# Performance work log

Hardware: AMD Instinct MI355X
Metric: run time of the kernel (lower is better)

Reference implementation:

```python
"""Hybrid streaming encoder trunk, one inference step (DEPTH layers) for two request groups.

Each layer (sandwich RMSNorm around both sub-layers):
  h  = RMSNorm_pre_mix(x)
  z  = h @ w_in                       # ONE combined projection, columns split as
                                      # [v_pool | B | C | u]  (512 | 512 | 512 | 512)
  head group A (4 channel groups x 128): multi-scale trailing mean pooling (windows
      2,4,8,16, cumulative-sum form) minus the token, per-group linear map, per-channel scale
  head group B (8 heads x 64): y = B * dwconv3_causal(C * u)
  each group output -> per-head RMSNorm; concat -> ONE output projection w_out
  x  = x + RMSNorm_post_mix(mix)
  h  = RMSNorm_pre_ffn(x)
  f  = w_down( silu(g) * v ),  [g | v] = dwconv3_causal(h @ w_up)
  x  = x + RMSNorm_post_ffn(f)
final RMSNorm on the trunk output.

Inputs:
  x_prompt        (BATCH, SEQ, D_MODEL)        first frames of new streams, positions 0..SEQ-1
  x_sample        (DEC_BATCH, DEC_SEQ, D_MODEL) next frames, positions PAST_LEN..PAST_LEN+DEC_SEQ-1
  state_pool      (DEPTH, DEC_BATCH, 15, 512)    last 15 pooling-input rows (v_pool)
  state_conv      (DEPTH, DEC_BATCH, 2, 512)     last 2 short-conv input rows (C*u)
  state_ffn_conv  (DEPTH, DEC_BATCH, 2, 2*D_FF)  last 2 up-projected FFN rows
  weights (leading DEPTH axis except g_final).

Output tuple:
  (y_prompt        (BATCH, SEQ, D_MODEL),
   y_sample        (DEC_BATCH, DEC_SEQ, D_MODEL),
   new_pool_prompt (DEPTH, BATCH, 15, 512),
   new_conv_prompt (DEPTH, BATCH, 2, 512),
   new_ffn_prompt  (DEPTH, BATCH, 2, 2*D_FF),
   new_pool_sample (DEPTH, DEC_BATCH, 15, 512),
   new_conv_sample (DEPTH, DEC_BATCH, 2, 512),
   new_ffn_sample  (DEPTH, DEC_BATCH, 2, 2*D_FF))
"""
import jax, jax.numpy as jnp
from jax import lax

D_MODEL = 1024
BATCH = 8
SEQ = 2048
DEPTH = 4
DEC_BATCH = 8
DEC_SEQ = 64
PAST_LEN = 1024

D_MIX = D_MODEL
D_POOL = D_MIX // 2
D_CONV = D_MIX - D_POOL
POOL_WINDOWS = (2, 4, 8, 16)
N_POOL_GROUPS = len(POOL_WINDOWS)
POOL_GROUP = D_POOL // N_POOL_GROUPS
POOL_STATE = max(POOL_WINDOWS) - 1
N_CONV_HEADS = 8
CONV_WIDTH = 3
D_FF = ((8 * D_MODEL // 3 + 127) // 128) * 128
D_IN = D_POOL + 3 * D_CONV
EPS = 1e-6


def rmsnorm(x, g):
    xf = x.astype(jnp.float32)
    y = xf * lax.rsqrt(jnp.mean(xf * xf, axis=-1, keepdims=True) + EPS)
    return (y * g.astype(jnp.float32)).astype(x.dtype)


def head_rmsnorm(x, n_heads, g):
    b, t, c = x.shape
    xf = x.astype(jnp.float32).reshape(b, t, n_heads, c // n_heads)
    y = xf * lax.rsqrt(jnp.mean(xf * xf, axis=-1, keepdims=True) + EPS)
    return (y.reshape(b, t, c) * g.astype(jnp.float32)).astype(x.dtype)


def causal_dwconv(x, buf, w):
    t = x.shape[1]
    xp = jnp.concatenate([buf.astype(x.dtype), x], axis=1)
    y = sum(w[k] * xp[:, k:k + t] for k in range(CONV_WIDTH))
    return y, xp[:, -(CONV_WIDTH - 1):]


def multiscale_pool(v, buf, offset):
    b, t, c = v.shape
    L = POOL_STATE
    xp = jnp.concatenate([buf.astype(v.dtype), v], axis=1)
    cs = jnp.cumsum(xp.astype(jnp.float32), axis=1)
    cs0 = jnp.concatenate([jnp.zeros((b, 1, c), jnp.float32), cs], axis=1)
    pos = offset + jnp.arange(t)
    means = []
    for gi, w in enumerate(POOL_WINDOWS):
        sl = slice(gi * POOL_GROUP, (gi + 1) * POOL_GROUP)
        s = cs0[:, L + 1:L + 1 + t, sl] - cs0[:, L + 1 - w:L + 1 - w + t, sl]
        cnt = jnp.minimum(pos + 1, w).astype(jnp.float32)[None, :, None]
        means.append(s / cnt)
    mean = jnp.concatenate(means, axis=-1)
    out = (mean - v.astype(jnp.float32)).astype(v.dtype)
    return out, xp[:, -L:]


def layer(x, pool_buf, conv_buf, ffn_buf, offset, w_in, pool_mix, pool_scale, conv_w,
          g_pool_out, g_conv_out, w_out, g_pre_mix, g_post_mix, g_pre_ffn, g_post_ffn,
          w_up, ffn_conv_w, w_down):
    b, t, _ = x.shape
    h = rmsnorm(x, g_pre_mix)
    z = h @ w_in
    v = z[..., :D_POOL]
    gb = z[..., D_POOL:D_POOL + D_CONV]
    gc = z[..., D_POOL + D_CONV:D_POOL + 2 * D_CONV]
    u = z[..., D_POOL + 2 * D_CONV:]
    pooled, new_pool = multiscale_pool(v, pool_buf, offset)
    ya = jnp.einsum('btgc,gcd->btgd', pooled.reshape(b, t, N_POOL_GROUPS, POOL_GROUP),
                    pool_mix).reshape(b, t, D_POOL) * pool_scale
    conv_out, new_conv = causal_dwconv(gc * u, conv_buf, conv_w)
    yb = gb * conv_out
    mix = jnp.concatenate([head_rmsnorm(ya, N_POOL_GROUPS, g_pool_out),
                           head_rmsnorm(yb, N_CONV_HEADS, g_conv_out)], axis=-1) @ w_out
    x = x + rmsnorm(mix, g_post_mix)
    h = rmsnorm(x, g_pre_ffn)
    up, new_ffn = causal_dwconv(h @ w_up, ffn_buf, ffn_conv_w)
    f = (jax.nn.silu(up[..., :D_FF]) * up[..., D_FF:]) @ w_down
    x = x + rmsnorm(f, g_post_ffn)
    return x, new_pool, new_conv, new_ffn


def setup_inputs(seed: int = 0) -> dict:
    key = jax.random.key(seed)
    ks = jax.random.split(key, 24)
    f32 = jnp.float32

    def nrm(k, shape, scale):
        return jax.random.normal(k, shape, f32) * scale

    def gain(k, shape):
        return 1.0 + 0.02 * jax.random.normal(k, shape, f32)

    return {
        "x_prompt": nrm(ks[0], (BATCH, SEQ, D_MODEL), 1.0),
        "x_sample": nrm(ks[1], (DEC_BATCH, DEC_SEQ, D_MODEL), 1.0),
        "state_pool": nrm(ks[2], (DEPTH, DEC_BATCH, POOL_STATE, D_POOL), 1.0),
        "state_conv": nrm(ks[3], (DEPTH, DEC_BATCH, CONV_WIDTH - 1, D_CONV), 1.0),
        "state_ffn_conv": nrm(ks[4], (DEPTH, DEC_BATCH, CONV_WIDTH - 1, 2 * D_FF), 1.0),
        "w_in": nrm(ks[5], (DEPTH, D_MODEL, D_IN), D_MODEL ** -0.5),
        "pool_mix": nrm(ks[6], (DEPTH, N_POOL_GROUPS, POOL_GROUP, POOL_GROUP), POOL_GROUP ** -0.5),
        "pool_scale": gain(ks[7], (DEPTH, D_POOL)),
        "conv_w": nrm(ks[8], (DEPTH, CONV_WIDTH, D_CONV), CONV_WIDTH ** -0.5),
        "g_pool_out": gain(ks[9], (DEPTH, D_POOL)),
        "g_conv_out": gain(ks[10], (DEPTH, D_CONV)),
        "w_out": nrm(ks[11], (DEPTH, D_MIX, D_MODEL), D_MIX ** -0.5),
        "g_pre_mix": gain(ks[12], (DEPTH, D_MODEL)),
        "g_post_mix": gain(ks[13], (DEPTH, D_MODEL)),
        "g_pre_ffn": gain(ks[14], (DEPTH, D_MODEL)),
        "g_post_ffn": gain(ks[15], (DEPTH, D_MODEL)),
        "w_up": nrm(ks[16], (DEPTH, D_MODEL, 2 * D_FF), D_MODEL ** -0.5),
        "ffn_conv_w": nrm(ks[17], (DEPTH, CONV_WIDTH, 2 * D_FF), CONV_WIDTH ** -0.5),
        "w_down": nrm(ks[18], (DEPTH, D_FF, D_MODEL), D_FF ** -0.5),
        "g_final": gain(ks[19], (D_MODEL,)),
    }


def reference(x_prompt, x_sample, state_pool, state_conv, state_ffn_conv, w_in, pool_mix,
              pool_scale, conv_w, g_pool_out, g_conv_out, w_out, g_pre_mix, g_post_mix,
              g_pre_ffn, g_post_ffn, w_up, ffn_conv_w, w_down, g_final):
    bp = x_prompt.shape[0]
    dt = x_prompt.dtype
    xp, xs = x_prompt, x_sample
    pool_p, conv_p, ffn_p, pool_s, conv_s, ffn_s = [], [], [], [], [], []
    for l in range(DEPTH):
        weights = (w_in[l], pool_mix[l], pool_scale[l], conv_w[l], g_pool_out[l], g_conv_out[l],
                   w_out[l], g_pre_mix[l], g_post_mix[l], g_pre_ffn[l], g_post_ffn[l],
                   w_up[l], ffn_conv_w[l], w_down[l])
        xp, a, c, f = layer(xp,
                            jnp.zeros((bp, POOL_STATE, D_POOL), dt),
                            jnp.zeros((bp, CONV_WIDTH - 1, D_CONV), dt),
                            jnp.zeros((bp, CONV_WIDTH - 1, 2 * D_FF), dt),
                            0, *weights)
        pool_p.append(a); conv_p.append(c); ffn_p.append(f)
        xs, a, c, f = layer(xs, state_pool[l], state_conv[l], state_ffn_conv[l],
                            PAST_LEN, *weights)
        pool_s.append(a); conv_s.append(c); ffn_s.append(f)
    y_prompt = rmsnorm(xp, g_final)
    y_sample = rmsnorm(xs, g_final)
    return (y_prompt, y_sample,
            jnp.stack(pool_p), jnp.stack(conv_p), jnp.stack(ffn_p),
            jnp.stack(pool_s), jnp.stack(conv_s), jnp.stack(ffn_s))
```

## Files before the change

### kernel.hip

```cpp
#include <hip/hip_runtime.h>
#include <hip/hip_cooperative_groups.h>
#include <cstdio>
#include <cstdint>
namespace cg = cooperative_groups;

namespace pg8 {
#define PG8_LAS __attribute__((address_space(3)))
typedef unsigned short bf16_t;
typedef short bf16x8 __attribute__((ext_vector_type(8)));
typedef float f32x4 __attribute__((ext_vector_type(4)));
typedef unsigned u32x4 __attribute__((ext_vector_type(4)));
constexpr int BM = 256, BK = 64, HALF = 128, HTB = HALF * BK * 2  , STAGE_BYTES = 8 * HTB, NXCD = 8, WGM = 8;

__host__ __device__ __forceinline__ int lds_byte(int r, int c) { const int st = (r >> 4) * 2 + (c >> 5), rr = r & 15, cc = c & 31, ob = rr * 64 + cc * 2; return st * 1024 + (ob ^ (((ob >> 9) & 1) << 5)); }
__host__ __device__ __forceinline__ void stage_rc(int b, int& R, int& C) { const int st = b / 1024, sb = b % 1024, swz = sb ^ (((sb >> 9) & 1) << 5); R = (st >> 1) * 16 + swz / 64; C = (st & 1) * 32 + (swz % 64) / 2; }
__host__ __device__ __forceinline__ int perm32(int rho) { const int n = rho >> 4, i = rho & 15; return 8 * (i >> 2) + 4 * n + (i & 3); }

__device__ __forceinline__ int lane_id_asm() { int l; asm volatile("v_mbcnt_lo_u32_b32 %0, -1, 0\n\tv_mbcnt_hi_u32_b32 %0, -1, %0" : "=v"(l)); return l; }
struct Unit { int pm, pn, ks, k0, nt; };
struct Gemm { const bf16_t* A; const bf16_t* Bt; int ld; };

struct MixedOrder {
    int nN, nP, nS, ntF, ntS, nwg, G, c;
    __host__ __device__ __forceinline__ void init(int N, int ntFull, int nSplit, int G_, int c_) { nN = N / BM; nP = 64 * nN; nS = nSplit; ntF = ntFull; ntS = nSplit ? ntFull / nSplit : 0; nwg = nP + 2 * nN * nS;   G = G_; c = c_; }
    __host__ __device__ __forceinline__ bool next(int i, Unit& u) const {
        const long L = (long)i * G + c; if (L >= nwg) return false;
        int wgid = (int)L;
        if (wgid < nP) {
            { const int q = nP / NXCD, xcd = wgid % NXCD, off = wgid / NXCD; wgid = xcd * q + off; }
            const int nig = WGM * nN, gid = wgid / nig, fm = gid * WGM;
            u.pm = fm + ((wgid % nig) % WGM); u.pn = (wgid % nig) / WGM; u.ks = 0; u.k0 = 0; u.nt = ntF;
        } else {
            wgid -= nP; u.ks = wgid % nS; const int t = wgid / nS; u.pm = 64 + t / nN; u.pn = t % nN; u.k0 = u.ks * ntS; u.nt = ntS;
        }
        return true;
    }
    __device__ __forceinline__ void a_ready(const Unit&) const {}
    __device__ __forceinline__ void done(const Unit&) const {}
};

struct SampleOrder {
    int nN, ntF, c;
    __host__ __device__ __forceinline__ void init(int N, int ntFull, int c_) { nN = N / BM; ntF = ntFull; c = c_; }
    __host__ __device__ __forceinline__ bool next(int i, Unit& u) const { if (i != 0 || c >= 2 * nN) return false; u.pm = 64 + c / nN; u.pn = c % nN; u.ks = 0; u.k0 = 0; u.nt = ntF; return true; }
    __device__ __forceinline__ void a_ready(const Unit&) const {}
    __device__ __forceinline__ void done(const Unit&) const {}
};
__device__ __forceinline__ unsigned cvt_pk_bf16(float lo, float hi) { unsigned r; asm volatile("v_cvt_pk_bf16_f32 %0, %1, %2" : "=v"(r) : "v"(lo), "v"(hi)); return r; }

struct EpiStore {
    static constexpr bool PERM = true, AFTER_DRAIN = false;
    bf16_t* O; int ldc; float* PART; const float* rs;
    __device__ __forceinline__ void operator()(const f32x4 (&acc)[2][2][4][2], const Unit& u, int wr, int wc, int fr, int fq) const {
        const int row0 = u.pm * BM + wr * 64 + fr, col0 = u.pn * BM + wc * 32 + 8 * fq;
        if (PART != nullptr && u.pm >= 64) {
            float* base = PART + (size_t)u.ks * 512 * ldc;
#pragma unroll
            for (int ai = 0; ai < 2; ++ai)
#pragma unroll
                for (int m = 0; m < 4; ++m) { float* rowp = base + (size_t)(row0 - 16384 + ai * HALF + m * 16) * ldc + col0;
#pragma unroll
                    for (int bj = 0; bj < 2; ++bj) { *(f32x4*)(rowp + bj * HALF) = acc[ai][bj][m][0]; *(f32x4*)(rowp + bj * HALF + 4) = acc[ai][bj][m][1]; } }
            return;
        }
#pragma unroll
        for (int ai = 0; ai < 2; ++ai)
#pragma unroll
            for (int m = 0; m < 4; ++m) { bf16_t* rowp = O + (size_t)(row0 + ai * HALF + m * 16) * ldc + col0; const float r = rs ? rs[row0 + ai * HALF + m * 16] : 1.0f;
#pragma unroll
                for (int bj = 0; bj < 2; ++bj) { const f32x4 v0 = acc[ai][bj][m][0] * r, v1 = acc[ai][bj][m][1] * r;
                    u32x4 w; w.x = cvt_pk_bf16(v0[0], v0[1]); w.y = cvt_pk_bf16(v0[2], v0[3]); w.z = cvt_pk_bf16(v1[0], v1[1]); w.w = cvt_pk_bf16(v1[2], v1[3]);
                    *(u32x4*)(rowp + bj * HALF) = w; } }
    }
};

__device__ __forceinline__ float silu_f(float x) { return x * __builtin_amdgcn_rcpf(1.0f + __expf(-x)); }

struct EpiUp {
    static constexpr bool PERM = true, AFTER_DRAIN = false;
    bf16_t* ACT; float* HEAD; float* TAIL; const float* cw; const float* rs;
    typedef float f32x2 __attribute__((ext_vector_type(2)));
    __device__ __forceinline__ void operator()(f32x4 (&acc)[2][2][4][2], const Unit& u, int wr, int wc, int fr, int fq) const {
        const int lane = fr + 16 * fq;
        { float rr[2][4];
#pragma unroll
          for (int ai = 0; ai < 2; ++ai)
#pragma unroll
              for (int m = 0; m < 4; ++m) rr[ai][m] = rs[u.pm * BM + ai * HALF + wr * 64 + m * 16 + fr];
#pragma unroll
          for (int ai = 0; ai < 2; ++ai)
#pragma unroll
              for (int m = 0; m < 4; ++m)
#pragma unroll
                  for (int bj = 0; bj < 2; ++bj) { acc[ai][bj][m][0] *= rr[ai][m]; acc[ai][bj][m][1] *= rr[ai][m]; } }
        const int src1 = (lane & 48) | ((fr + 15) & 15), src2 = (lane & 48) | ((fr + 14) & 15);
        const int chl = wc * 32 + 8 * fq, ch0 = u.pn * 128 + chl;
        f32x2 wgk[3], wvk[3], wgn[3], wvn[3];
#pragma unroll
        for (int k = 0; k < 3; ++k) { wgk[k] = *(const f32x2*)(cw + k * 5632 + ch0); wvk[k] = *(const f32x2*)(cw + k * 5632 + 2816 + ch0); }
        unsigned pw[2][4][4];
#pragma unroll
        for (int gi = 0; gi < 4; ++gi) {
            const int n = gi >> 1, jp = gi & 1;
            if (gi < 3) {
#pragma unroll
                for (int k = 0; k < 3; ++k) { wgn[k] = *(const f32x2*)(cw + k * 5632 + ch0 + 2 * (gi + 1)); wvn[k] = *(const f32x2*)(cw + k * 5632 + 2816 + ch0 + 2 * (gi + 1)); }
            }
#pragma unroll
            for (int ai = 0; ai < 2; ++ai) {
                float av[4][2];
#pragma unroll
                for (int jj = 0; jj < 2; ++jj) {
                    const int j = 2 * jp + jj;
                    float s1g[4], s2g[4], s1v[4], s2v[4];
#pragma unroll
                    for (int m = 0; m < 4; ++m) {
                        s1g[m] = __shfl(acc[ai][0][m][n][j], src1); s2g[m] = __shfl(acc[ai][0][m][n][j], src2);
                        s1v[m] = __shfl(acc[ai][1][m][n][j], src1); s2v[m] = __shfl(acc[ai][1][m][n][j], src2);
                    }
#pragma unroll
                    for (int m = 0; m < 4; ++m) {
                        const int mp = m > 0 ? m - 1 : 0;
                        const float g0 = acc[ai][0][m][n][j], g1 = fr >= 1 ? s1g[m] : s1g[mp], g2 = fr >= 2 ? s2g[m] : s2g[mp];
                        const float v0 = acc[ai][1][m][n][j], v1 = fr >= 1 ? s1v[m] : s1v[mp], v2 = fr >= 2 ? s2v[m] : s2v[mp];
                        const float cgv = wgk[0][jj] * g2 + wgk[1][jj] * g1 + wgk[2][jj] * g0;
                        const float cvv = wvk[0][jj] * v2 + wvk[1][jj] * v1 + wvk[2][jj] * v0;
                        av[m][jj] = silu_f(cgv) * cvv;
                    }
                }
#pragma unroll
                for (int m = 0; m < 4; ++m) pw[ai][m][gi] = cvt_pk_bf16(av[m][0], av[m][1]);
                __builtin_amdgcn_sched_barrier(0);
            }
            if (gi < 3) {
#pragma unroll
                for (int k = 0; k < 3; ++k) { wgk[k] = wgn[k]; wvk[k] = wvn[k]; }
            }
        }
#pragma unroll
        for (int ai = 0; ai < 2; ++ai) {
            const int blk = 4 * u.pm + 2 * ai + wr;
            if (fr < 2) {
#pragma unroll
                for (int bj = 0; bj < 2; ++bj)
#pragma unroll
                    for (int n = 0; n < 2; ++n) *(f32x4*)(HEAD + ((size_t)blk * 2 + fr) * 5632 + u.pn * 256 + bj * 128 + chl + 4 * n) = acc[ai][bj][0][n];
            }
            if (fr >= 14) {
#pragma unroll
                for (int bj = 0; bj < 2; ++bj)
#pragma unroll
                    for (int n = 0; n < 2; ++n) *(f32x4*)(TAIL + ((size_t)blk * 2 + (fr - 14)) * 5632 + u.pn * 256 + bj * 128 + chl + 4 * n) = acc[ai][bj][3][n];
            }
#pragma unroll
            for (int m = 0; m < 4; ++m) {
                if (m > 0 || fr >= 2) {
                    u32x4 w; w.x = pw[ai][m][0]; w.y = pw[ai][m][1]; w.z = pw[ai][m][2]; w.w = pw[ai][m][3];
                    *(u32x4*)(ACT + (size_t)(64 * blk + 16 * m + fr) * 2816 + ch0) = w;
                }
            }
        }
    }
};

template <class Epi, class Sched, bool ALIGN_EPI = false, bool SP2 = false>
__device__ __forceinline__ void gemm_phase(PG8_LAS unsigned char* lds, const Gemm g, const Sched& S, const Epi& E, const int wave_s) {
    const int wid = wave_s, lane = lane_id_asm(), tid = wid * 64 + lane, wr = wid >> 2, wc = wid & 3, fr = lane & 15, fq = lane >> 4;
    const int K = g.ld;
    unsigned voffA[2], voffB[2];
#pragma unroll
    for (int i = 0; i < 2; ++i) { int R, C; stage_rc(tid * 16 + i * 8192, R, C); const int Rb = Epi::PERM ? ((R & ~31) + perm32(R & 31)) : R;
        voffA[i] = (unsigned)(R * K + C) * 2u; voffB[i] = (unsigned)(Rb * K + C) * 2u; }
    const size_t kstep = (size_t)(BK * 2);
    const size_t hstep = (size_t)HALF * K * 2;
    const size_t tstep = 2 * hstep;
    const unsigned ldsw = (unsigned)wid * 1024u;
    const int aoff = lds_byte(wr * 64 + fr, fq * 8), boff = lds_byte(wc * 32 + fr, fq * 8);
#define PG8_SA(b, h) (((b) * 2 + (h)) * HTB)
#define PG8_SB(b, h) ((4 + (b) * 2 + (h)) * HTB)
#define PG8_STAGE(bufoff, gbase, voff) do { _Pragma("unroll") for (int _i = 0; _i < 2; ++_i) \
        __builtin_amdgcn_global_load_lds((const unsigned*)((const char*)(gbase) + (voff)[_i]), (PG8_LAS unsigned*)(lds + (bufoff) + ldsw + _i * 8192), 16, 0, 0); } while (0)
#define PG8_LDA(dst, b, h) do { _Pragma("unroll") for (int m = 0; m < 4; ++m) _Pragma("unroll") for (int k = 0; k < 2; ++k) dst[m][k] = *(const PG8_LAS bf16x8*)(lds + PG8_SA(b, h) + aoff + m * 2048 + k * 1024); } while (0)
#define PG8_LDB(dst, b, h) do { _Pragma("unroll") for (int n = 0; n < 2; ++n) _Pragma("unroll") for (int k = 0; k < 2; ++k) dst[n][k] = *(const PG8_LAS bf16x8*)(lds + PG8_SB(b, h) + boff + n * 2048 + k * 1024); } while (0)
#define PG8_MMA(ai, bj, At, Bt) do { __builtin_amdgcn_s_setprio(1); _Pragma("unroll") for (int m = 0; m < 4; ++m) _Pragma("unroll") for (int n = 0; n < 2; ++n) _Pragma("unroll") for (int k = 0; k < 2; ++k) \
        acc[ai][bj][m][n] = __builtin_amdgcn_mfma_f32_16x16x32_bf16(Bt[n][k], At[m][k], acc[ai][bj][m][n], 0, 0, 0); __builtin_amdgcn_s_setprio(0); } while (0)
#define PG8_WAIT_V(n) asm volatile("s_waitcnt vmcnt(" #n ")" ::: "memory")
#define PG8_WAIT_L(n) asm volatile("s_waitcnt lgkmcnt(" #n ")" ::: "memory")
#define PG8_BAR __builtin_amdgcn_s_barrier()
#define PG8_SCHED __builtin_amdgcn_sched_barrier(0)
    Unit cur, nxt; int ui = 0;
    if (!S.next(0, cur)) return;
    f32x4 acc[2][2][4][2];
#pragma unroll
    for (int a = 0; a < 2; ++a)
#pragma unroll
        for (int b = 0; b < 2; ++b)
#pragma unroll
            for (int m = 0; m < 4; ++m)
#pragma unroll
                for (int n = 0; n < 2; ++n) acc[a][b][m][n] = (f32x4){0.f, 0.f, 0.f, 0.f};
    bf16x8 At[4][2], B0[2][2], B1[2][2];
    const char* cA = (const char*)g.A + (size_t)cur.pm * tstep + (size_t)cur.k0 * kstep; const char* cB = (const char*)g.Bt + (size_t)cur.pn * tstep + (size_t)cur.k0 * kstep;
    S.a_ready(cur);
    if constexpr (SP2) {
        PG8_STAGE(PG8_SB(0, 0), cB, voffB); PG8_STAGE(PG8_SB(0, 1), cB + hstep, voffB); PG8_STAGE(PG8_SA(0, 0), cA, voffA); PG8_STAGE(PG8_SA(0, 1), cA + hstep, voffA);
        if (wr == 1) PG8_BAR;
        PG8_WAIT_V(2); PG8_BAR;
        PG8_STAGE(PG8_SB(1, 0), cB + kstep, voffB); PG8_STAGE(PG8_SA(1, 0), cA + kstep, voffA); PG8_STAGE(PG8_SB(1, 1), cB + hstep + kstep, voffB);
        PG8_WAIT_V(6); PG8_BAR;
    } else {
        PG8_STAGE(PG8_SB(0, 0), cB, voffB); PG8_STAGE(PG8_SA(0, 0), cA, voffA); PG8_STAGE(PG8_SB(0, 1), cB + hstep, voffB); PG8_STAGE(PG8_SA(0, 1), cA + hstep, voffA);
        if (wr == 1) PG8_BAR;
        PG8_WAIT_V(4); PG8_BAR;
        PG8_STAGE(PG8_SB(1, 0), cB + kstep, voffB); PG8_STAGE(PG8_SA(1, 0), cA + kstep, voffA); PG8_STAGE(PG8_SB(1, 1), cB + hstep + kstep, voffB);
        PG8_WAIT_V(6); PG8_BAR;
    }
    for (;;) {
        const bool has_next = S.next(ui + 1, nxt); const int nt = cur.nt;
        const char* nA = has_next ? (const char*)g.A + (size_t)nxt.pm * tstep + (size_t)nxt.k0 * kstep : cA; const char* nB = has_next ? (const char*)g.Bt + (size_t)nxt.pn * tstep + (size_t)nxt.k0 * kstep : cB;
        for (int t = 0; t < nt; t += 2) {
            const bool last = (t == nt - 2);
            const char* a1 = cA + (size_t)(t + 1) * kstep;
            const char* a2 = last ? nA : cA + (size_t)(t + 2) * kstep; const char* b2 = last ? nB : cB + (size_t)(t + 2) * kstep;
            const char* a3 = a2 + kstep; const char* b3 = b2 + kstep;
            if (last && has_next) S.a_ready(nxt);
            if constexpr (SP2) {
            PG8_LDB(B0, 0, 0); PG8_LDB(B1, 0, 1); PG8_SCHED; PG8_LDA(At, 0, 0); PG8_STAGE(PG8_SA(1, 1), a1 + hstep, voffA);
            PG8_WAIT_V(8); PG8_WAIT_L(0); PG8_BAR; PG8_MMA(0, 0, At, B0); PG8_MMA(0, 1, At, B1); PG8_BAR; PG8_SCHED;
            PG8_LDA(At, 0, 1); PG8_STAGE(PG8_SB(0, 0), b2, voffB); PG8_STAGE(PG8_SB(0, 1), b2 + hstep, voffB); PG8_STAGE(PG8_SA(0, 0), a2, voffA);
            PG8_WAIT_V(8); PG8_WAIT_L(0); PG8_BAR; PG8_MMA(1, 0, At, B0); PG8_MMA(1, 1, At, B1); PG8_BAR; PG8_SCHED;
            PG8_LDB(B0, 1, 0); PG8_LDB(B1, 1, 1); PG8_SCHED; PG8_LDA(At, 1, 0); PG8_STAGE(PG8_SA(0, 1), a2 + hstep, voffA);
            PG8_WAIT_V(8); PG8_WAIT_L(0); PG8_BAR; PG8_MMA(0, 0, At, B0); PG8_MMA(0, 1, At, B1); PG8_BAR; PG8_SCHED;
            PG8_LDA(At, 1, 1); PG8_STAGE(PG8_SB(1, 0), b3, voffB); PG8_STAGE(PG8_SB(1, 1), b3 + hstep, voffB); PG8_STAGE(PG8_SA(1, 0), a3, voffA);
            PG8_WAIT_V(8); PG8_WAIT_L(0); PG8_BAR; PG8_MMA(1, 0, At, B0); PG8_MMA(1, 1, At, B1); PG8_BAR; PG8_SCHED;
            } else {
            PG8_LDB(B0, 0, 0); PG8_SCHED; PG8_LDA(At, 0, 0); PG8_STAGE(PG8_SA(1, 1), a1 + hstep, voffA);
            PG8_WAIT_L(8); PG8_BAR; PG8_WAIT_L(0); PG8_MMA(0, 0, At, B0); PG8_BAR; PG8_SCHED;
            PG8_LDB(B1, 0, 1); PG8_STAGE(PG8_SB(0, 0), b2, voffB);
            PG8_BAR; PG8_WAIT_L(0); PG8_MMA(0, 1, At, B1); PG8_BAR;
            PG8_LDA(At, 0, 1); PG8_STAGE(PG8_SA(0, 0), a2, voffA);
            PG8_BAR; PG8_WAIT_L(0); PG8_MMA(1, 0, At, B0); PG8_BAR; PG8_SCHED;
            PG8_STAGE(PG8_SB(0, 1), b2 + hstep, voffB);
            PG8_WAIT_V(6); PG8_BAR; PG8_MMA(1, 1, At, B1); PG8_BAR;
            PG8_LDB(B0, 1, 0); PG8_SCHED; PG8_LDA(At, 1, 0); PG8_STAGE(PG8_SA(0, 1), a2 + hstep, voffA);
            PG8_WAIT_L(8); PG8_BAR; PG8_WAIT_L(0); PG8_MMA(0, 0, At, B0); PG8_BAR; PG8_SCHED;
            PG8_LDB(B1, 1, 1); PG8_STAGE(PG8_SB(1, 0), b3, voffB);
            PG8_BAR; PG8_WAIT_L(0); PG8_MMA(0, 1, At, B1); PG8_BAR;
            PG8_LDA(At, 1, 1); PG8_STAGE(PG8_SA(1, 0), a3, voffA);
            PG8_BAR; PG8_WAIT_L(0); PG8_MMA(1, 0, At, B0); PG8_BAR; PG8_SCHED;
            PG8_STAGE(PG8_SB(1, 1), b3 + hstep, voffB);
            PG8_WAIT_V(6); PG8_BAR; PG8_MMA(1, 1, At, B1); PG8_BAR;
            }
        }
        if constexpr (ALIGN_EPI) { if (wr == 0) PG8_BAR; }
        if constexpr (!Epi::AFTER_DRAIN) { E(acc, cur, wr, wc, fr, fq); S.done(cur); }
        if (!has_next) break;
#pragma unroll
        for (int a = 0; a < 2; ++a)
#pragma unroll
            for (int b = 0; b < 2; ++b)
#pragma unroll
                for (int m = 0; m < 4; ++m)
#pragma unroll
                    for (int n = 0; n < 2; ++n) acc[a][b][m][n] = (f32x4){0.f, 0.f, 0.f, 0.f};
        cur = nxt; cA = nA; cB = nB; ++ui;
        if constexpr (ALIGN_EPI) { if (wr == 1) PG8_BAR; }
    }
    PG8_WAIT_V(0);
    if constexpr (!ALIGN_EPI) { if (wr == 0) PG8_BAR; }
    PG8_BAR;
    if constexpr (Epi::AFTER_DRAIN) { E.fused(acc, cur, wr, wc, fr, fq, lds, wid, lane); S.done(cur); }
#undef PG8_SA
#undef PG8_SB
#undef PG8_STAGE
#undef PG8_LDA
#undef PG8_LDB
#undef PG8_MMA
#undef PG8_WAIT_V
#undef PG8_WAIT_L
#undef PG8_BAR
#undef PG8_SCHED
}
}

#define LAS __attribute__((address_space(3)))
typedef unsigned short bf16;
typedef unsigned v4u __attribute__((ext_vector_type(4)));
typedef unsigned v2u __attribute__((ext_vector_type(2)));
typedef float f32x4 __attribute__((ext_vector_type(4)));
typedef short bf16x8 __attribute__((ext_vector_type(8)));

constexpr int M = 16896, MP = 16384, D = 1024, DIN = 2048, DFF = 2816, DUP = 5632, DEPTH = 4;
constexpr float EPS = 1e-6f;
constexpr int LDS_BYTES = 147456;
constexpr size_t OUT_POOL_P = (size_t)M * D, OUT_CONV_P = OUT_POOL_P + 245760, OUT_FFN_P = OUT_CONV_P + 32768,
                 OUT_POOL_S = OUT_FFN_P + 360448, OUT_CONV_S = OUT_POOL_S + 245760, OUT_FFN_S = OUT_CONV_S + 32768, OUT_END = OUT_FFN_S + 360448;
constexpr size_t MiB = 1u << 20;
constexpr size_t WS_RS = 65536;
constexpr size_t WS_WIN = 1 * MiB, WS_WOUT = 5 * MiB, WS_WUP = 7 * MiB, WS_WDN = 18 * MiB, WS_PMT = 18 * MiB + 5767168, WS_XB = 24 * MiB;
constexpr size_t WS_Z = 57 * MiB, WS_MIXIN = 123 * MiB, WS_MIX = 156 * MiB, WS_PART = 189 * MiB;
constexpr int NS_OUT = 8, NS_DN = 11;
constexpr size_t WS_ACT = 57 * MiB, WS_HEAD = 222 * MiB, WS_TAIL = 234 * MiB, WS_END = 246 * MiB;
static_assert(WS_PMT + 4 * 16384 * 2 <= WS_XB && WS_ACT + (size_t)M * DFF * 2 <= WS_MIX && WS_HEAD + 264 * 2 * 5632 * 4 <= WS_TAIL && WS_TAIL + 264 * 2 * 5632 * 4 <= WS_END, "ws map");

struct Args { const float* in[20]; float* out; unsigned char* ws; };

#define LDS_WAIT() asm volatile("s_waitcnt lgkmcnt(0)" ::: "memory")
__device__ __forceinline__ unsigned f2bf(float f) { unsigned u = __builtin_bit_cast(unsigned, f); return (u + 0x7fffu + ((u >> 16) & 1u)) >> 16; }
__device__ __forceinline__ unsigned pk2(float lo, float hi) { unsigned r; asm("v_cvt_pk_bf16_f32 %0, %1, %2" : "=v"(r) : "v"(lo), "v"(hi)); return r; }
__device__ __forceinline__ float bflo(unsigned w) { return __uint_as_float(w << 16); }
__device__ __forceinline__ float bfhi(unsigned w) { return __uint_as_float(w & 0xffff0000u); }
__device__ __forceinline__ float wave_sum(float v) {
#pragma unroll
    for (int o = 1; o < 64; o <<= 1) v += __shfl_xor(v, o);
    return v;
}
__device__ __forceinline__ float dot4(f32x4 a) { return (a[0] * a[0] + a[1] * a[1]) + (a[2] * a[2] + a[3] * a[3]); }

__device__ __forceinline__ void transpose_item(const float* W, int K, int N, const float* gain_k0, bf16* WT, int mode, LAS float* scr, int item, int lane) {
    const int nblk = N / 32, kb = item / nblk, nb = item % nblk, k0 = 64 * kb, n0 = 32 * nb;
    { f32x4 v[8]; const int kr = lane >> 3, cc = 4 * (lane & 7);
#pragma unroll
      for (int i = 0; i < 8; ++i) v[i] = *(const f32x4*)(W + (size_t)(k0 + 8 * i + kr) * N + n0 + cc);
#pragma unroll
      for (int i = 0; i < 8; ++i) { const int kk = 8 * i + kr; const float g = gain_k0 ? gain_k0[kk] : 1.0f; LAS float* d = scr + kk * 33 + cc; d[0] = v[i][0] * g; d[1] = v[i][1] * g; d[2] = v[i][2] * g; d[3] = v[i][3] * g; } }
    LDS_WAIT(); asm volatile("" ::: "memory");
    int drow = n0;
    if (mode == 1) drow = n0 < DFF ? 256 * (n0 >> 7) + (n0 & 127) : 256 * ((n0 - DFF) >> 7) + 128 + ((n0 - DFF) & 127);
    const int c = lane & 7;
#pragma unroll
    for (int j = 0; j < 4; ++j) { const int n = (lane >> 3) + 8 * j; const LAS float* s = scr + (8 * c) * 33 + n;
        v4u o; o.x = pk2(s[0 * 33], s[1 * 33]); o.y = pk2(s[2 * 33], s[3 * 33]); o.z = pk2(s[4 * 33], s[5 * 33]); o.w = pk2(s[6 * 33], s[7 * 33]);
        *(v4u*)(WT + (size_t)(drow + n) * K + k0 + 8 * c) = o; }
    LDS_WAIT(); asm volatile("" ::: "memory");
}

__device__ __forceinline__ void convert_weights(const Args& a, int l, LAS float* scr, int gw, int NGW, int lane_) {
    const int lane = pg8::lane_id_asm(); (void)lane_;
    constexpr int I_IN = 16 * 64, I_OUT = 16 * 32, I_UP = 16 * 176, I_DN = 44 * 32, I_PM = 4 * 8, NITEMS = I_IN + I_OUT + I_UP + I_DN + I_PM;
    bf16* WIN = (bf16*)(a.ws + WS_WIN); bf16* WOUT = (bf16*)(a.ws + WS_WOUT); bf16* WUP = (bf16*)(a.ws + WS_WUP); bf16* WDN = (bf16*)(a.ws + WS_WDN); bf16* PMT = (bf16*)(a.ws + WS_PMT);
    for (int it = gw; it < NITEMS; it += NGW) {
        int r = it;
        if (r < I_IN) { const int k0 = 64 * (r / 64); transpose_item(a.in[5] + (size_t)l * D * DIN, D, DIN, a.in[12] + l * D + k0, WIN, 0, scr, r, lane); continue; } r -= I_IN;
        if (r < I_OUT) { const int k0 = 64 * (r / 32); const float* gn = k0 < 512 ? a.in[9] + l * 512 + k0 : a.in[10] + l * 512 + (k0 - 512);
            transpose_item(a.in[11] + (size_t)l * D * D, D, D, gn, WOUT, 0, scr, r, lane); continue; } r -= I_OUT;
        if (r < I_UP) { const int k0 = 64 * (r / 176); transpose_item(a.in[16] + (size_t)l * D * DUP, D, DUP, a.in[14] + l * D + k0, WUP, 1, scr, r, lane); continue; } r -= I_UP;
        if (r < I_DN) { transpose_item(a.in[18] + (size_t)l * DFF * D, DFF, D, nullptr, WDN, 0, scr, r, lane); continue; } r -= I_DN;
        const int g = r >> 3; transpose_item(a.in[6] + (size_t)(l * 4 + g) * 16384, 128, 128, nullptr, PMT + (size_t)g * 16384, 0, scr, r & 7, lane);
    }
}

__device__ __forceinline__ void x_prologue(const Args& a, int gw, int NGW, int lane_) {
    const int lane = pg8::lane_id_asm(); (void)lane_;
    bf16* XB = (bf16*)(a.ws + WS_XB); float* RS = (float*)(a.ws + WS_RS);
    for (int mb = gw; mb < M; mb += 2 * NGW) {
        f32x4 x[2][4];
#pragma unroll
        for (int r = 0; r < 2; ++r) { const int m = mb + r * NGW;
            if (m < M) { const float* src = m < MP ? a.in[0] + (size_t)m * D : a.in[1] + (size_t)(m - MP) * D;
#pragma unroll
                for (int j = 0; j < 2; ++j) { x[r][2 * j] = *(const f32x4*)(src + 8 * lane + 512 * j); x[r][2 * j + 1] = *(const f32x4*)(src + 8 * lane + 512 * j + 4); } } }
#pragma unroll
        for (int r = 0; r < 2; ++r) { const int m = mb + r * NGW;
            if (m < M) { float ss = 0.f;
#pragma unroll
                for (int j = 0; j < 4; ++j) ss += dot4(x[r][j]);
                const float rs = rsqrtf(wave_sum(ss) * (1.0f / D) + EPS);
                if (lane == 0) RS[m] = rs;
#pragma unroll
                for (int j = 0; j < 2; ++j) { v4u o; o.x = pk2(x[r][2 * j][0], x[r][2 * j][1]); o.y = pk2(x[r][2 * j][2], x[r][2 * j][3]); o.z = pk2(x[r][2 * j + 1][0], x[r][2 * j + 1][1]); o.w = pk2(x[r][2 * j + 1][2], x[r][2 * j + 1][3]);
                    *(v4u*)(XB + (size_t)m * D + 8 * lane + 512 * j) = o; } } }
    }
}

__device__ __forceinline__ void unpack8(v4u q, float (&f)[8]) { f[0] = bflo(q.x); f[1] = bfhi(q.x); f[2] = bflo(q.y); f[3] = bfhi(q.y); f[4] = bflo(q.z); f[5] = bfhi(q.z); f[6] = bflo(q.w); f[7] = bfhi(q.w); }

__device__ __forceinline__ void add8(float (&s)[8], v4u q) { s[0] += bflo(q.x); s[1] += bfhi(q.x); s[2] += bflo(q.y); s[3] += bfhi(q.y); s[4] += bflo(q.z); s[5] += bfhi(q.z); s[6] += bflo(q.w); s[7] += bfhi(q.w); }
__device__ __forceinline__ void sub8(float (&s)[8], v4u q) { s[0] -= bflo(q.x); s[1] -= bfhi(q.x); s[2] -= bflo(q.y); s[3] -= bfhi(q.y); s[4] -= bflo(q.z); s[5] -= bfhi(q.z); s[6] -= bflo(q.w); s[7] -= bfhi(q.w); }
__device__ __forceinline__ v4u pack_pool(const float (&s)[8], float inv, v4u qc) {
    v4u p; p.x = pk2(s[0] * inv - bflo(qc.x), s[1] * inv - bfhi(qc.x)); p.y = pk2(s[2] * inv - bflo(qc.y), s[3] * inv - bfhi(qc.y));
    p.z = pk2(s[4] * inv - bflo(qc.z), s[5] * inv - bfhi(qc.z)); p.w = pk2(s[6] * inv - bflo(qc.w), s[7] * inv - bfhi(qc.w)); return p; }
template <int W>
__device__ __forceinline__ void pool_rows(const bf16* Z, int seqrow0, int tb, int cg, bool sample, v4u (&pool)[4], v4u (&cur)[4]) {
    constexpr int R = W + 3;
    v4u q[R];
#pragma unroll
    for (int r = 0; r < R; ++r) { const int tr = tb - (W - 1) + r; q[r] = *(const v4u*)(Z + (size_t)(seqrow0 + (tr >= 0 ? tr : 0)) * DIN + cg); if (tr < 0) q[r] = (v4u){0u, 0u, 0u, 0u}; }
    float s[8];
#pragma unroll
    for (int i = 0; i < 8; ++i) s[i] = 0.f;
#pragma unroll
    for (int r = 0; r < W; ++r) add8(s, q[r]);
#pragma unroll
    for (int i = 0; i < 4; ++i) {
        if (i > 0) { add8(s, q[W - 1 + i]); sub8(s, q[i - 1]); }
        const int t = tb + i; const int cnt = sample ? W : (t + 1 < W ? t + 1 : W);
        cur[i] = q[W - 1 + i]; pool[i] = pack_pool(s, 1.0f / (float)cnt, cur[i]);
    }
}
__device__ __forceinline__ void pool_rows_state(const bf16* Z, const float* sp, int seqrow0, int tb, int cg, int W, v4u (&pool)[4], v4u (&cur)[4]) {
#pragma unroll
    for (int i = 0; i < 4; ++i) {
        const int t = tb + i; float s[8];
#pragma unroll
        for (int k = 0; k < 8; ++k) s[k] = 0.f;
        for (int j = 0; j < W; ++j) { const int tr = t - j;
            if (tr >= 0) add8(s, *(const v4u*)(Z + (size_t)(seqrow0 + tr) * DIN + cg));
            else { const float* p = sp + (size_t)(15 + tr) * 512 + cg; const f32x4 a0 = *(const f32x4*)p, a1 = *(const f32x4*)(p + 4);
                s[0] += a0[0]; s[1] += a0[1]; s[2] += a0[2]; s[3] += a0[3]; s[4] += a1[0]; s[5] += a1[1]; s[6] += a1[2]; s[7] += a1[3]; } }
        cur[i] = *(const v4u*)(Z + (size_t)(seqrow0 + t) * DIN + cg); pool[i] = pack_pool(s, 1.0f / (float)W, cur[i]);
    }
}

__device__ __forceinline__ void mixer_phase(const Args& a, int l, int it0, int itn, int its, int lane_, LAS unsigned char* wlds  ) {
    const int lane = pg8::lane_id_asm(); (void)lane_;
    const bf16* Z = (const bf16*)(a.ws + WS_Z); bf16* MIXIN = (bf16*)(a.ws + WS_MIXIN); const bf16* PMT = (const bf16*)(a.ws + WS_PMT);
    const float* state_pool = a.in[2]; const float* state_conv = a.in[3];
    const float* pool_scale = a.in[7] + l * 512; const float* conv_w = a.in[8] + l * 3 * 512;
    const int fr = lane & 15, fq = lane >> 4;
    for (int it = it0; it < itn; it += its) {
        const int tb = it / 5, task = it - tb * 5;
        const int m0 = tb * 16; const bool sample = m0 >= MP;
        int seq, t0, T; if (!sample) { seq = m0 >> 11; t0 = m0 & 2047; T = 2048; } else { seq = (m0 - MP) >> 6; t0 = (m0 - MP) & 63; T = 64; }
        const int seqrow0 = m0 - t0;
        if (task < 4) {
            const int g = task;
            const bool last = (t0 + 16 == T);
            float* out_pool = a.out + (sample ? OUT_POOL_S : OUT_POOL_P) + (size_t)(l * 8 + seq) * 15 * 512;
            { const int cg = g * 128 + 8 * fr, tbq = t0 + 4 * fq;
              v4u pool[4], cur[4];
              if (sample && t0 == 0) pool_rows_state(Z, state_pool + (size_t)(l * 8 + seq) * 15 * 512, seqrow0, tbq, cg, 2 << g, pool, cur);
              else if (g == 0) pool_rows<2>(Z, seqrow0, tbq, cg, sample, pool, cur);
              else if (g == 1) pool_rows<4>(Z, seqrow0, tbq, cg, sample, pool, cur);
              else if (g == 2) pool_rows<8>(Z, seqrow0, tbq, cg, sample, pool, cur);
              else pool_rows<16>(Z, seqrow0, tbq, cg, sample, pool, cur);
#pragma unroll
              for (int i = 0; i < 4; ++i) {
                  *(LAS v4u*)(wlds + (4 * fq + i) * 272 + 16 * fr) = pool[i];
                  const int ti = 4 * fq + i;
                  if (last && ti >= 1) { float* op = out_pool + (size_t)(ti - 1) * 512 + cg;
                      *(f32x4*)op = (f32x4){bflo(cur[i].x), bfhi(cur[i].x), bflo(cur[i].y), bfhi(cur[i].y)}; *(f32x4*)(op + 4) = (f32x4){bflo(cur[i].z), bfhi(cur[i].z), bflo(cur[i].w), bfhi(cur[i].w)}; }
              } }
            LDS_WAIT(); asm volatile("" ::: "memory");
            bf16x8 pf[4];
#pragma unroll
            for (int ks = 0; ks < 4; ++ks) pf[ks] = *(const LAS bf16x8*)(wlds + fr * 272 + ks * 64 + fq * 16);
            f32x4 ya[8]; float ss = 0.f;
#pragma unroll
            for (int n = 0; n < 8; ++n) {
                f32x4 acc = {0.f, 0.f, 0.f, 0.f};
                const int drow = 32 * (n >> 1) + 8 * (fr >> 2) + 4 * (n & 1) + (fr & 3);
#pragma unroll
                for (int ks = 0; ks < 4; ++ks) {
                    const bf16x8 wf = *(const bf16x8*)(PMT + (size_t)g * 16384 + (size_t)drow * 128 + ks * 32 + fq * 8);
                    acc = __builtin_amdgcn_mfma_f32_16x16x32_bf16(wf, pf[ks], acc, 0, 0, 0);
                }
                const f32x4 sc = *(const f32x4*)(pool_scale + g * 128 + 32 * (n >> 1) + 8 * fq + 4 * (n & 1));
                acc = acc * sc; ya[n] = acc; ss += dot4(acc);
            }
            ss += __shfl_xor(ss, 16); ss += __shfl_xor(ss, 32);
            const float rs = rsqrtf(ss * (1.0f / 128.0f) + EPS);
#pragma unroll
            for (int np = 0; np < 4; ++np) { v4u o; o.x = pk2(ya[2 * np][0] * rs, ya[2 * np][1] * rs); o.y = pk2(ya[2 * np][2] * rs, ya[2 * np][3] * rs); o.z = pk2(ya[2 * np + 1][0] * rs, ya[2 * np + 1][1] * rs); o.w = pk2(ya[2 * np + 1][2] * rs, ya[2 * np + 1][3] * rs);
                *(v4u*)(MIXIN + (size_t)(m0 + fr) * D + g * 128 + 32 * np + 8 * fq) = o; }
            LDS_WAIT(); asm volatile("" ::: "memory");
        } else {
            const int c0 = lane * 8;
            float* out_conv = a.out + (sample ? OUT_CONV_S : OUT_CONV_P) + (size_t)(l * 8 + seq) * 2 * 512;
            float w0[8], w1[8], w2[8], cm2[8], cm1[8];
            { const f32x4 q0 = *(const f32x4*)(conv_w + c0), q1 = *(const f32x4*)(conv_w + c0 + 4); w0[0] = q0[0]; w0[1] = q0[1]; w0[2] = q0[2]; w0[3] = q0[3]; w0[4] = q1[0]; w0[5] = q1[1]; w0[6] = q1[2]; w0[7] = q1[3]; }
            { const f32x4 q0 = *(const f32x4*)(conv_w + 512 + c0), q1 = *(const f32x4*)(conv_w + 512 + c0 + 4); w1[0] = q0[0]; w1[1] = q0[1]; w1[2] = q0[2]; w1[3] = q0[3]; w1[4] = q1[0]; w1[5] = q1[1]; w1[6] = q1[2]; w1[7] = q1[3]; }
            { const f32x4 q0 = *(const f32x4*)(conv_w + 1024 + c0), q1 = *(const f32x4*)(conv_w + 1024 + c0 + 4); w2[0] = q0[0]; w2[1] = q0[1]; w2[2] = q0[2]; w2[3] = q0[3]; w2[4] = q1[0]; w2[5] = q1[1]; w2[6] = q1[2]; w2[7] = q1[3]; }
            if (t0 > 0) {
                float gc[8], u[8];
                unpack8(*(const v4u*)(Z + (size_t)(m0 - 2) * DIN + 1024 + c0), gc); unpack8(*(const v4u*)(Z + (size_t)(m0 - 2) * DIN + 1536 + c0), u);
// ... 298 lines not shown
```

Before: 2.325 ms.

## Permute A rows in FFN-up GEMM so conv taps sit in-lane, reducing shuffles

Result: faster. 2.251 ms (-3.2%).

```diff
diff --git a/kernel.hip b/kernel.hip
--- a/kernel.hip
+++ b/kernel.hip
@@ -49,7 +49,7 @@
 __device__ __forceinline__ unsigned cvt_pk_bf16(float lo, float hi) { unsigned r; asm volatile("v_cvt_pk_bf16_f32 %0, %1, %2" : "=v"(r) : "v"(lo), "v"(hi)); return r; }
 
 struct EpiStore {
-    static constexpr bool PERM = true, AFTER_DRAIN = false;
+    static constexpr bool PERM = true, AFTER_DRAIN = false, APERM = false;
     bf16_t* O; int ldc; float* PART; const float* rs;
     __device__ __forceinline__ void operator()(const f32x4 (&acc)[2][2][4][2], const Unit& u, int wr, int wc, int fr, int fq) const {
         const int row0 = u.pm * BM + wr * 64 + fr, col0 = u.pn * BM + wc * 32 + 8 * fq;
@@ -77,23 +77,22 @@
 __device__ __forceinline__ float silu_f(float x) { return x * __builtin_amdgcn_rcpf(1.0f + __expf(-x)); }
 
 struct EpiUp {
-    static constexpr bool PERM = true, AFTER_DRAIN = false;
+    static constexpr bool PERM = true, AFTER_DRAIN = false, APERM = true;
     bf16_t* ACT; float* HEAD; float* TAIL; const float* cw; const float* rs;
     typedef float f32x2 __attribute__((ext_vector_type(2)));
+    static __device__ __forceinline__ f32x2 shr1(f32x2 v) { const int l = lane_id_asm(); const int src = (l & 48) | ((l + 15) & 15); f32x2 r; r.x = __shfl(v.x, src); r.y = __shfl(v.y, src); return r; }
     __device__ __forceinline__ void operator()(f32x4 (&acc)[2][2][4][2], const Unit& u, int wr, int wc, int fr, int fq) const {
-        const int lane = fr + 16 * fq;
         { float rr[2][4];
 #pragma unroll
           for (int ai = 0; ai < 2; ++ai)
 #pragma unroll
-              for (int m = 0; m < 4; ++m) rr[ai][m] = rs[u.pm * BM + ai * HALF + wr * 64 + m * 16 + fr];
+              for (int m = 0; m < 4; ++m) rr[ai][m] = rs[u.pm * BM + ai * HALF + wr * 64 + 4 * fr + m];
 #pragma unroll
           for (int ai = 0; ai < 2; ++ai)
 #pragma unroll
               for (int m = 0; m < 4; ++m)
 #pragma unroll
                   for (int bj = 0; bj < 2; ++bj) { acc[ai][bj][m][0] *= rr[ai][m]; acc[ai][bj][m][1] *= rr[ai][m]; } }
-        const int src1 = (lane & 48) | ((fr + 15) & 15), src2 = (lane & 48) | ((fr + 14) & 15);
         const int chl = wc * 32 + 8 * fq, ch0 = u.pn * 128 + chl;
         f32x2 wgk[3], wvk[3], wgn[3], wvn[3];
 #pragma unroll
@@ -101,35 +100,31 @@
         unsigned pw[2][4][4];
 #pragma unroll
         for (int gi = 0; gi < 4; ++gi) {
-            const int n = gi >> 1, jp = gi & 1;
+            const int n = gi >> 1, j0 = 2 * (gi & 1);
             if (gi < 3) {
 #pragma unroll
                 for (int k = 0; k < 3; ++k) { wgn[k] = *(const f32x2*)(cw + k * 5632 + ch0 + 2 * (gi + 1)); wvn[k] = *(const f32x2*)(cw + k * 5632 + 2816 + ch0 + 2 * (gi + 1)); }
             }
 #pragma unroll
             for (int ai = 0; ai < 2; ++ai) {
-                float av[4][2];
-#pragma unroll
-                for (int jj = 0; jj < 2; ++jj) {
-                    const int j = 2 * jp + jj;
-                    float s1g[4], s2g[4], s1v[4], s2v[4];
-#pragma unroll
-                    for (int m = 0; m < 4; ++m) {
-                        s1g[m] = __shfl(acc[ai][0][m][n][j], src1); s2g[m] = __shfl(acc[ai][0][m][n][j], src2);
-                        s1v[m] = __shfl(acc[ai][1][m][n][j], src1); s2v[m] = __shfl(acc[ai][1][m][n][j], src2);
-                    }
-#pragma unroll
-                    for (int m = 0; m < 4; ++m) {
-                        const int mp = m > 0 ? m - 1 : 0;
-                        const float g0 = acc[ai][0][m][n][j], g1 = fr >= 1 ? s1g[m] : s1g[mp], g2 = fr >= 2 ? s2g[m] : s2g[mp];
-                        const float v0 = acc[ai][1][m][n][j], v1 = fr >= 1 ? s1v[m] : s1v[mp], v2 = fr >= 2 ? s2v[m] : s2v[mp];
-                        const float cgv = wgk[0][jj] * g2 + wgk[1][jj] * g1 + wgk[2][jj] * g0;
-                        const float cvv = wvk[0][jj] * v2 + wvk[1][jj] * v1 + wvk[2][jj] * v0;
-                        av[m][jj] = silu_f(cgv) * cvv;
-                    }
+                f32x2 xg[4], xv[4];
+#pragma unroll
+                for (int m = 0; m < 4; ++m) { xg[m] = (f32x2){acc[ai][0][m][n][j0], acc[ai][0][m][n][j0 + 1]}; xv[m] = (f32x2){acc[ai][1][m][n][j0], acc[ai][1][m][n][j0 + 1]}; }
+                const f32x2 g3 = shr1(xg[3]), g2 = shr1(xg[2]), v3 = shr1(xv[3]), v2 = shr1(xv[2]);
+                f32x2 cg[4], cv[4];
+                cg[0] = wgk[0] * g2 + wgk[1] * g3 + wgk[2] * xg[0];        cv[0] = wvk[0] * v2 + wvk[1] * v3 + wvk[2] * xv[0];
+                cg[1] = wgk[0] * g3 + wgk[1] * xg[0] + wgk[2] * xg[1];     cv[1] = wvk[0] * v3 + wvk[1] * xv[0] + wvk[2] * xv[1];
+                cg[2] = wgk[0] * xg[0] + wgk[1] * xg[1] + wgk[2] * xg[2];  cv[2] = wvk[0] * xv[0] + wvk[1] * xv[1] + wvk[2] * xv[2];
+                cg[3] = wgk[0] * xg[1] + wgk[1] * xg[2] + wgk[2] * xg[3];  cv[3] = wvk[0] * xv[1] + wvk[1] * xv[2] + wvk[2] * xv[3];
+#pragma unroll
+                for (int m = 0; m < 4; ++m) {
+                    const f32x2 t = cg[m] * (-1.4426950408889634f);
+                    f32x2 e; e.x = __builtin_amdgcn_exp2f(t.x); e.y = __builtin_amdgcn_exp2f(t.y);
+                    const f32x2 d = e + 1.0f;
+                    f32x2 s; s.x = __builtin_amdgcn_rcpf(d.x); s.y = __builtin_amdgcn_rcpf(d.y);
+                    const f32x2 o = (cg[m] * s) * cv[m];
+                    pw[ai][m][gi] = cvt_pk_bf16(o.x, o.y);
                 }
-#pragma unroll
-                for (int m = 0; m < 4; ++m) pw[ai][m][gi] = cvt_pk_bf16(av[m][0], av[m][1]);
                 __builtin_amdgcn_sched_barrier(0);
             }
             if (gi < 3) {
@@ -140,23 +135,27 @@
 #pragma unroll
         for (int ai = 0; ai < 2; ++ai) {
             const int blk = 4 * u.pm + 2 * ai + wr;
-            if (fr < 2) {
-#pragma unroll
-                for (int bj = 0; bj < 2; ++bj)
-#pragma unroll
-                    for (int n = 0; n < 2; ++n) *(f32x4*)(HEAD + ((size_t)blk * 2 + fr) * 5632 + u.pn * 256 + bj * 128 + chl + 4 * n) = acc[ai][bj][0][n];
-            }
-            if (fr >= 14) {
-#pragma unroll
-                for (int bj = 0; bj < 2; ++bj)
-#pragma unroll
-                    for (int n = 0; n < 2; ++n) *(f32x4*)(TAIL + ((size_t)blk * 2 + (fr - 14)) * 5632 + u.pn * 256 + bj * 128 + chl + 4 * n) = acc[ai][bj][3][n];
+            if (fr == 0) {
+#pragma unroll
+                for (int m = 0; m < 2; ++m)
+#pragma unroll
+                    for (int bj = 0; bj < 2; ++bj)
+#pragma unroll
+                        for (int n = 0; n < 2; ++n) *(f32x4*)(HEAD + ((size_t)blk * 2 + m) * 5632 + u.pn * 256 + bj * 128 + chl + 4 * n) = acc[ai][bj][m][n];
+            }
+            if (fr == 15) {
+#pragma unroll
+                for (int m = 2; m < 4; ++m)
+#pragma unroll
+                    for (int bj = 0; bj < 2; ++bj)
+#pragma unroll
+                        for (int n = 0; n < 2; ++n) *(f32x4*)(TAIL + ((size_t)blk * 2 + (m - 2)) * 5632 + u.pn * 256 + bj * 128 + chl + 4 * n) = acc[ai][bj][m][n];
             }
 #pragma unroll
             for (int m = 0; m < 4; ++m) {
-                if (m > 0 || fr >= 2) {
+                if (m >= 2 || fr > 0) {
                     u32x4 w; w.x = pw[ai][m][0]; w.y = pw[ai][m][1]; w.z = pw[ai][m][2]; w.w = pw[ai][m][3];
-                    *(u32x4*)(ACT + (size_t)(64 * blk + 16 * m + fr) * 2816 + ch0) = w;
+                    *(u32x4*)(ACT + (size_t)(64 * blk + 4 * fr + m) * 2816 + ch0) = w;
                 }
             }
         }
@@ -170,7 +169,8 @@
     unsigned voffA[2], voffB[2];
 #pragma unroll
     for (int i = 0; i < 2; ++i) { int R, C; stage_rc(tid * 16 + i * 8192, R, C); const int Rb = Epi::PERM ? ((R & ~31) + perm32(R & 31)) : R;
-        voffA[i] = (unsigned)(R * K + C) * 2u; voffB[i] = (unsigned)(Rb * K + C) * 2u; }
+        const int Ra = Epi::APERM ? ((R & ~63) + 4 * (R & 15) + ((R & 63) >> 4)) : R;
+        voffA[i] = (unsigned)(Ra * K + C) * 2u; voffB[i] = (unsigned)(Rb * K + C) * 2u; }
     const size_t kstep = (size_t)(BK * 2);
     const size_t hstep = (size_t)HALF * K * 2;
     const size_t tstep = 2 * hstep;
```
